# Kernel optimization log

Hardware: AMD Instinct MI355X
Metric: run time of the kernel (lower is better)

Reference implementation:

```python
"""Hybrid bidirectional encoder trunk (1 layer) with parallel, gated token-mixer branches.

Layer:
  x = x + 1/2 * SwiGLU_1(RMSNorm(x))                      (macaron first half-step)
  h = RMSNorm(x)
  [q | k | v | f | g_a | g_b] = h @ W_in                   (single combined input projection)
  y_a = WindowGQA(q, k, v; per-head sink, shared T5 bias) @ W_a   (branch A -> D_MODEL)
  y_b = Re(FFT2_{pos, group-ch}(f)) @ W_b                  (branch B -> D_MODEL)
  x = x + (sigmoid(g_a) * y_a + sigmoid(g_b) * y_b) @ W_out
  x = x + 1/2 * SwiGLU_2(RMSNorm(x))                      (macaron second half-step)
out = RMSNorm_final(x)

Inputs: x (BATCH, SEQ, D_MODEL) float32 plus parameters (layer-stacked with leading DEPTH axis,
except the relative-position bias table which is shared by all layers).
Output: (BATCH, SEQ, D_MODEL).
"""
import jax, jax.numpy as jnp
from jax import lax
import numpy as np

D_MODEL = 1024
BATCH = 8
SEQ = 2048
DEPTH = 1

N_HEADS = 8
N_KV = 2
GQ = N_HEADS // N_KV
HD = 64
Q_WIDTH = N_HEADS * HD
KV_WIDTH = N_KV * HD
WINDOW = 128
BLK = 128
N_FGROUPS = 4
FG_DIM = 128
F_WIDTH = N_FGROUPS * FG_DIM
N_BUCKETS = 32
MAX_DIST = 128
D_FF = 2816
EPS = 1e-6
NEG = -1e30
IN_WIDTH = Q_WIDTH + 2 * KV_WIDTH + F_WIDTH + 2 * D_MODEL


def _rms(x, g):
    xf = x.astype(jnp.float32)
    y = xf * lax.rsqrt(jnp.mean(xf * xf, axis=-1, keepdims=True) + EPS)
    return (y * g.astype(jnp.float32)).astype(x.dtype)


def _swiglu(h, w_up, w_down):
    gate, up = jnp.split(h @ w_up, 2, axis=-1)
    return (jax.nn.silu(gate) * up) @ w_down


def _t5_bucket_and_rel():
    """Static relative offsets (key - query) inside a 3-block key window and their T5 buckets."""
    rel = (np.arange(3 * BLK)[None, :] - BLK) - np.arange(BLK)[:, None]
    half = N_BUCKETS // 2
    max_exact = half // 2
    ret = (rel > 0).astype(np.int32) * half
    n = np.abs(rel)
    n_safe = np.maximum(n, 1).astype(np.float32)
    large = max_exact + (np.log(n_safe / max_exact) / np.log(MAX_DIST / max_exact)
                         * (half - max_exact)).astype(np.int32)
    large = np.minimum(large, half - 1)
    bucket = ret + np.where(n < max_exact, n, large)
    return rel, bucket.astype(np.int32)


def _window_attention(q, k, v, sink, rel_bias):
    B, S = q.shape[0], q.shape[1]
    nb = S // BLK
    qb = q.reshape(B, nb, BLK, N_KV, GQ, HD).astype(jnp.float32)
    pad = ((0, 0), (BLK, BLK), (0, 0))
    kp = jnp.pad(k, pad).reshape(B, nb + 2, BLK, N_KV, HD)
    vp = jnp.pad(v, pad).reshape(B, nb + 2, BLK, N_KV, HD)

    def win(t):
        return jnp.concatenate([t[:, :-2], t[:, 1:-1], t[:, 2:]], axis=2).astype(jnp.float32)

    kw, vw = win(kp), win(vp)
    s = jnp.einsum('bnqkgd,bnjkd->bnkgqj', qb, kw) * (HD ** -0.5)

    rel, bucket = _t5_bucket_and_rel()
    bias = rel_bias.astype(jnp.float32)[bucket]
    bias = jnp.transpose(bias, (2, 0, 1)).reshape(N_KV, GQ, BLK, 3 * BLK)
    key_idx = np.arange(nb)[:, None] * BLK - BLK + np.arange(3 * BLK)[None, :]
    mask = (np.abs(rel) <= WINDOW)[None] & ((key_idx >= 0) & (key_idx < S))[:, None, :]
    mask = jnp.asarray(mask)[None, :, None, None]
    s = jnp.where(mask, s + bias, NEG)

    sk = sink.astype(jnp.float32).reshape(1, 1, N_KV, GQ, 1, 1)
    m = jnp.maximum(s.max(axis=-1, keepdims=True), sk)
    p = jnp.exp(s - m)
    w = p / (p.sum(axis=-1, keepdims=True) + jnp.exp(sk - m))
    o = jnp.einsum('bnkgqj,bnjkd->bnqkgd', w, vw)
    return o.reshape(B, S, Q_WIDTH).astype(q.dtype)


def _fourier_mix(f):
    B, S = f.shape[0], f.shape[1]
    fg = f.astype(jnp.float32).reshape(B, S, N_FGROUPS, FG_DIM)
    y = jnp.fft.fft2(fg, axes=(1, 3), norm="ortho").real
    return y.reshape(B, S, F_WIDTH).astype(f.dtype)


def setup_inputs(seed: int = 0) -> dict:
    key = jax.random.key(seed)
    ks = jax.random.split(key, 20)
    f32 = jnp.float32

    def w(k, shape, fan_in):
        return jax.random.normal(k, shape, f32) * (fan_in ** -0.5)

    def gain(k, shape):
        return 1.0 + 0.02 * jax.random.normal(k, shape, f32)

    return {
        "x": jax.random.normal(ks[0], (BATCH, SEQ, D_MODEL), f32),
        "g_ffn1": gain(ks[1], (DEPTH, D_MODEL)),
        "w_up1": w(ks[2], (DEPTH, D_MODEL, 2 * D_FF), D_MODEL),
        "w_down1": w(ks[3], (DEPTH, D_FF, D_MODEL), D_FF),
        "g_mix": gain(ks[4], (DEPTH, D_MODEL)),
        "w_in": w(ks[5], (DEPTH, D_MODEL, IN_WIDTH), D_MODEL),
        "b_gate": 0.01 * jax.random.normal(ks[6], (DEPTH, 2 * D_MODEL), f32),
        "sink": 0.5 * jax.random.normal(ks[7], (DEPTH, N_HEADS), f32),
        "rel_bias": 0.5 * jax.random.normal(ks[8], (N_BUCKETS, N_HEADS), f32),
        "w_branch_a": w(ks[9], (DEPTH, Q_WIDTH, D_MODEL), Q_WIDTH),
        "w_branch_b": w(ks[10], (DEPTH, F_WIDTH, D_MODEL), F_WIDTH),
        "w_out": w(ks[11], (DEPTH, D_MODEL, D_MODEL), D_MODEL),
        "g_ffn2": gain(ks[12], (DEPTH, D_MODEL)),
        "w_up2": w(ks[13], (DEPTH, D_MODEL, 2 * D_FF), D_MODEL),
        "w_down2": w(ks[14], (DEPTH, D_FF, D_MODEL), D_FF),
        "g_final": gain(ks[15], (D_MODEL,)),
    }


def reference(x, g_ffn1, w_up1, w_down1, g_mix, w_in, b_gate, sink, rel_bias,
              w_branch_a, w_branch_b, w_out, g_ffn2, w_up2, w_down2, g_final):
    o_q = Q_WIDTH
    o_k = o_q + KV_WIDTH
    o_v = o_k + KV_WIDTH
    o_f = o_v + F_WIDTH
    for l in range(DEPTH):
        x = x + 0.5 * _swiglu(_rms(x, g_ffn1[l]), w_up1[l], w_down1[l])
        h = _rms(x, g_mix[l])
        z = h @ w_in[l]
        q, k, v = z[..., :o_q], z[..., o_q:o_k], z[..., o_k:o_v]
        f = z[..., o_v:o_f]
        gates = jax.nn.sigmoid(z[..., o_f:] + b_gate[l])
        gate_a, gate_b = gates[..., :D_MODEL], gates[..., D_MODEL:]
        y_a = _window_attention(q, k, v, sink[l], rel_bias) @ w_branch_a[l]
        y_b = _fourier_mix(f) @ w_branch_b[l]
        x = x + (gate_a * y_a + gate_b * y_b) @ w_out[l]
        x = x + 0.5 * _swiglu(_rms(x, g_ffn2[l]), w_up2[l], w_down2[l])
    return _rms(x, g_final)
```

## Files before the change

### kernel.hip

```cpp
#include <hip/hip_runtime.h>
#include <cstdio>
#include <cstdint>
#include <cmath>

#define LAS __attribute__((address_space(3)))
#define GAS __attribute__((address_space(1)))
typedef unsigned short bf16_t;
typedef short bf16x8 __attribute__((ext_vector_type(8)));
typedef float f32x4 __attribute__((ext_vector_type(4)));
typedef float f32x16 __attribute__((ext_vector_type(16)));
typedef unsigned u32x4 __attribute__((ext_vector_type(4)));
typedef float f32x2_t __attribute__((ext_vector_type(2)));
typedef __bf16 bf16x2_t __attribute__((ext_vector_type(2)));
typedef short s16x4 __attribute__((ext_vector_type(4)));

constexpr int DM = 1024, NB = 8, SEQ = 2048, MTOK = NB * SEQ, DFF = 2816, NUP = 2 * DFF, INW = 3328;
constexpr int KAB = 1536;
constexpr float LOG2E = 1.4426950408889634f;
constexpr float QSCALE = 0.125f * LOG2E;
constexpr float RMS_EPS = 1e-6f;

__device__ __forceinline__ unsigned cvtpk(float lo, float hi) { f32x2_t v = {lo, hi}; bf16x2_t b = __builtin_convertvector(v, bf16x2_t); return __builtin_bit_cast(unsigned, b); }
__device__ __forceinline__ u32x4 pack8(f32x4 a, f32x4 b) { u32x4 w; w.x = cvtpk(a[0], a[1]); w.y = cvtpk(a[2], a[3]); w.z = cvtpk(b[0], b[1]); w.w = cvtpk(b[2], b[3]); return w; }
__device__ __forceinline__ float bf2f(unsigned short h) { return __builtin_bit_cast(float, (unsigned)h << 16); }
// ... 239 lines not shown
        asm volatile("" : "+v"(fr), "+v"(fq));
        const int part = u.pm >> 3, k0 = (u.pm & 7) * 256 + wr * 64 + fr;
#pragma unroll
        for (int ai = 0; ai < 2; ++ai)
#pragma unroll
            for (int m = 0; m < 4; ++m) { const int k = k0 + ai * 128 + m * 16; bf16_t* base = AOPQ + ((size_t)(b * SEQ + k)) * KAB + 512 + part * 128 + wc * 32 + 8 * fq;
#pragma unroll
                for (int bj = 0; bj < 2; ++bj) *(u32x4*)(base + (u.pn * 2 + bj) * 256) = pack8(acc[ai][bj][m][0], acc[ai][bj][m][1]); }
    }
};
struct EpiGate {
    static constexpr bool AFTER_DRAIN = false; static constexpr int MID_T = 8;
    const bf16_t* GATES; bf16_t* MX;
    __device__ __forceinline__ void scale(Acc& acc, const Unit& u, int wr, int wc, int fr, int fq, int goff) const {
        asm volatile("" : "+v"(fr), "+v"(fq));
#pragma unroll
        for (int ai = 0; ai < 2; ++ai)
#pragma unroll
            for (int m = 0; m < 4; ++m) { const int row = u.pm * 256 + ai * 128 + wr * 64 + m * 16 + fr;
#pragma unroll
                for (int bj = 0; bj < 2; ++bj) { const u32x4 w = *(const u32x4*)(GATES + (size_t)row * 2048 + goff + u.pn * 256 + bj * 128 + wc * 32 + 8 * fq);
                    f32x4 s0, s1; s0[0] = __builtin_bit_cast(float, w.x << 16); s0[1] = __builtin_bit_cast(float, w.x & 0xffff0000u); s0[2] = __builtin_bit_cast(float, w.y << 16); s0[3] = __builtin_bit_cast(float, w.y & 0xffff0000u);
                    s1[0] = __builtin_bit_cast(float, w.z << 16); s1[1] = __builtin_bit_cast(float, w.z & 0xffff0000u); s1[2] = __builtin_bit_cast(float, w.w << 16); s1[3] = __builtin_bit_cast(float, w.w & 0xffff0000u);
                    acc[ai][bj][m][0] = acc[ai][bj][m][0] * s0; acc[ai][bj][m][1] = acc[ai][bj][m][1] * s1; }
                asm volatile("" : "+v"(acc[ai][0][m][0]), "+v"(acc[ai][0][m][1]), "+v"(acc[ai][1][m][0]), "+v"(acc[ai][1][m][1]));
                if (m & 1) asm volatile("" ::: "memory"); }
    }
    __device__ __forceinline__ void mid(Acc& acc, const Unit& u, int wr, int wc, int fr, int fq) const { scale(acc, u, wr, wc, fr, fq, 0); }
    __device__ __forceinline__ void operator()(Acc& acc, const Unit& u, int wr, int wc, int fr, int fq) const {
        scale(acc, u, wr, wc, fr, fq, DM);
#pragma unroll
        for (int ai = 0; ai < 2; ++ai)
#pragma unroll
            for (int m = 0; m < 4; ++m) { const int row = u.pm * 256 + ai * 128 + wr * 64 + m * 16 + fr;
#pragma unroll
                for (int bj = 0; bj < 2; ++bj) *(u32x4*)(MX + (size_t)row * DM + u.pn * 256 + bj * 128 + wc * 32 + 8 * fq) = pack8(acc[ai][bj][m][0], acc[ai][bj][m][1]); }
    }
};

namespace att {
constexpr int LDS_K = 0, LDS_V = 49152, LDS_OST = 98304;
__device__ __forceinline__ int crow(int r, int hi) { return (r & 3) + 8 * (r >> 2) + 4 * hi; }
__device__ __forceinline__ int t5_bucket(int rel) {
    const int n = rel < 0 ? -rel : rel; int b;
    if (n < 8) b = n; else if (n < 12) b = 8; else if (n < 16) b = 9; else if (n < 23) b = 10; else if (n < 32) b = 11; else if (n < 46) b = 12; else if (n < 64) b = 13; else if (n < 91) b = 14; else b = 15;
    return b + (rel > 0 ? 16 : 0);
}
__device__ __forceinline__ s16x4 vtr(const LAS unsigned char* p) { typedef short v4i16_t __attribute__((ext_vector_type(4))); return __builtin_bit_cast(s16x4, __builtin_amdgcn_ds_read_tr16_b64_v4i16((LAS v4i16_t*)p)); }
__device__ __forceinline__ unsigned short f2bf(float f) { unsigned u = __builtin_bit_cast(unsigned, f); return (unsigned short)((u + 0x7fffu + ((u >> 16) & 1u)) >> 16); }

__device__ __forceinline__ void attn_unit(LAS unsigned char* ring, LAS float* biasT  , LAS float* wsfAll  , const bf16_t* QKV, bf16_t* AOPQ,
                                          const float* sink, const float* relb, int b, int kvh, int n) {
    const int tid = threadIdx.x, lane = tid & 63, r32 = lane & 31, hi = lane >> 5, wid = __builtin_amdgcn_readfirstlane(tid >> 6);
    for (int t = tid; t < 4 * 257; t += 512) { const int g = t / 257, idx = t - g * 257; biasT[g * 260 + idx] = relb[t5_bucket(idx - 128) * 8 + kvh * 4 + g] * LOG2E; }
    const int tlo = (n == 0) ? 2 : 0, thi = (n == 15) ? 3 : 5;
    const size_t rowb = (size_t)b * SEQ; const int key0 = 128 * (n - 1);
    for (int t = tlo; t <= thi; ++t) {
        const bf16_t* ks = QKV + (rowb + key0 + 64 * t + lane) * 768 + 512 + kvh * 64 + wid * 8;
        __builtin_amdgcn_global_load_lds((const unsigned*)ks, (LAS unsigned*)(ring + LDS_K + t * 8192 + wid * 1024), 16, 0, 0);
        const bf16_t* vs = QKV + (rowb + key0 + 64 * t + 16 * (wid & 3) + (lane >> 2)) * 768 + 640 + kvh * 64 + (wid >> 2) * 32 + (lane & 3) * 8;
        __builtin_amdgcn_global_load_lds((const unsigned*)vs, (LAS unsigned*)(ring + LDS_V + t * 8192 + wid * 1024), 16, 0, 0);
    }
    asm volatile("s_waitcnt vmcnt(0) lgkmcnt(0)" ::: "memory"); __builtin_amdgcn_s_barrier(); asm volatile("" ::: "memory");
    const int g = wid >> 1, h = kvh * 4 + g;
    LAS float* wsf = wsfAll + wid * 64; const LAS float* bT = biasT + g * 260;
    const float sinkl = sink[h] * LOG2E;
    for (int qq = 0; qq < 2; ++qq) {
        const int q0 = (wid & 1) * 64 + 32 * qq, qpos = 128 + q0 + r32;
        const bf16_t* qp = QKV + (rowb + 128 * n + q0 + r32) * 768 + h * 64 + hi * 8;
        bf16x8 qr[4];
#pragma unroll
        for (int d0 = 0; d0 < 4; ++d0) qr[d0] = *(const bf16x8*)(qp + d0 * 16);
        float m_run = sinkl, l_run = hi ? 0.f : 1.f;
        f32x16 o0, o1;
#pragma unroll
        for (int r = 0; r < 16; ++r) { o0[r] = 0.f; o1[r] = 0.f; }
        int t0 = q0 >> 6, t1 = (287 + q0) >> 6; t0 = t0 < tlo ? tlo : t0; t1 = t1 > thi ? thi : t1;
        for (int t = t0; t <= t1; ++t) {
            f32x16 p0, p1;
#pragma unroll
            for (int r = 0; r < 16; ++r) { p0[r] = 0.f; p1[r] = 0.f; }
            const LAS unsigned char* kb = ring + LDS_K + t * 8192 + hi * 1024 + r32 * 16;
#pragma unroll
            for (int d0 = 0; d0 < 4; ++d0) { const bf16x8 k0 = *(const LAS bf16x8*)(kb + d0 * 2048), k1 = *(const LAS bf16x8*)(kb + d0 * 2048 + 512);
                p0 = __builtin_amdgcn_mfma_f32_32x32x16_bf16(k0, qr[d0], p0, 0, 0, 0); p1 = __builtin_amdgcn_mfma_f32_32x32x16_bf16(k1, qr[d0], p1, 0, 0, 0); }
            const int base = 64 * t - qpos + 128;
            float tm = -INFINITY;
#pragma unroll
            for (int r = 0; r < 16; ++r) { const int i0 = base + crow(r, hi), i1 = i0 + 32;
                const int c0 = i0 < 0 ? 0 : (i0 > 256 ? 256 : i0), c1 = i1 < 0 ? 0 : (i1 > 256 ? 256 : i1);
                const float b0 = bT[c0], b1 = bT[c1];
                p0[r] = (i0 >= 0 && i0 <= 256) ? p0[r] + b0 : -INFINITY; p1[r] = (i1 >= 0 && i1 <= 256) ? p1[r] + b1 : -INFINITY;
                tm = fmaxf(tm, fmaxf(p0[r], p1[r])); }
            tm = fmaxf(tm, __shfl_xor(tm, 32));
            const float mn = fmaxf(m_run, tm), alpha = __builtin_amdgcn_exp2f(m_run - mn); m_run = mn;
            float rs = 0.f;
#pragma unroll
            for (int r = 0; r < 16; ++r) { p0[r] = __builtin_amdgcn_exp2f(p0[r] - mn); p1[r] = __builtin_amdgcn_exp2f(p1[r] - mn); rs += p0[r] + p1[r]; }
            l_run = l_run * alpha + rs;
            if (hi == 0) wsf[r32] = alpha;
            asm volatile("s_waitcnt lgkmcnt(0)" ::: "memory");
#pragma unroll
            for (int r = 0; r < 16; ++r) { const float a = wsf[crow(r, hi)]; o0[r] *= a; o1[r] *= a; }
            u32x4 pw[4];
            pw[0] = (u32x4){cvtpk(p0[0], p0[1]), cvtpk(p0[2], p0[3]), cvtpk(p0[4], p0[5]), cvtpk(p0[6], p0[7])};
            pw[1] = (u32x4){cvtpk(p0[8], p0[9]), cvtpk(p0[10], p0[11]), cvtpk(p0[12], p0[13]), cvtpk(p0[14], p0[15])};
            pw[2] = (u32x4){cvtpk(p1[0], p1[1]), cvtpk(p1[2], p1[3]), cvtpk(p1[4], p1[5]), cvtpk(p1[6], p1[7])};
            pw[3] = (u32x4){cvtpk(p1[8], p1[9]), cvtpk(p1[10], p1[11]), cvtpk(p1[12], p1[13]), cvtpk(p1[14], p1[15])};
            const LAS unsigned char* vb = ring + LDS_V + t * 8192 + ((lane >> 4) & 1) * 32 + (lane & 3) * 8 + (4 * hi + ((lane & 15) >> 2)) * 64;
#pragma unroll
            for (int ks = 0; ks < 4; ++ks) {
                const s16x4 l0 = vtr(vb + ks * 1024), h0 = vtr(vb + ks * 1024 + 512), l1 = vtr(vb + 4096 + ks * 1024), h1 = vtr(vb + 4096 + ks * 1024 + 512);
                const bf16x8 v0 = (bf16x8){l0[0], l0[1], l0[2], l0[3], h0[0], h0[1], h0[2], h0[3]}, v1 = (bf16x8){l1[0], l1[1], l1[2], l1[3], h1[0], h1[1], h1[2], h1[3]};
                const bf16x8 pa = __builtin_bit_cast(bf16x8, pw[ks]);
                o0 = __builtin_amdgcn_mfma_f32_32x32x16_bf16(pa, v0, o0, 0, 0, 0); o1 = __builtin_amdgcn_mfma_f32_32x32x16_bf16(pa, v1, o1, 0, 0, 0);
            }
        }
        const float lt = l_run + __shfl_xor(l_run, 32);
        if (hi == 0) wsf[32 + r32] = lt;
        asm volatile("s_waitcnt lgkmcnt(0)" ::: "memory");
        LAS unsigned short* stg = (LAS unsigned short*)(ring + LDS_OST + wid * 4096);
#pragma unroll
        for (int r = 0; r < 16; ++r) { const int orow = crow(r, hi); const float rli = __builtin_amdgcn_rcpf(wsf[32 + orow]);
            stg[orow * 64 + r32] = f2bf(o0[r] * rli); stg[orow * 64 + 32 + r32] = f2bf(o1[r] * rli); }
        asm volatile("s_waitcnt lgkmcnt(0)" ::: "memory");
#pragma unroll
        for (int i = 0; i < 4; ++i) { const int row = i * 8 + (lane >> 3), ch = lane & 7; const u32x4 v = *(const LAS u32x4*)(stg + row * 64 + ch * 8);
            *(u32x4*)(AOPQ + (rowb + 128 * n + q0 + row) * KAB + h * 64 + ch * 8) = v; }
        asm volatile("s_waitcnt lgkmcnt(0)" ::: "memory");
    }
}
}

constexpr size_t MiB = 1u << 20;
constexpr size_t WS_CTL = 0, CTL_ZERO_BYTES = 64 * 1024;
constexpr size_t WS_RS = 256 * 1024;
constexpr size_t RS_BYTES = (size_t)MTOK * 4 * 4;
constexpr size_t WS_WUP1 = 2 * MiB;
constexpr size_t WS_WDN1 = WS_WUP1 + 11 * MiB;
constexpr size_t WS_WIN = WS_WDN1 + 11 * MiB / 2;
constexpr size_t WS_WAB = WS_WIN + 13 * MiB / 2;
constexpr size_t WS_WO = WS_WAB + 3 * MiB;
constexpr size_t WS_WUP2 = WS_WO + 2 * MiB;
constexpr size_t WS_WDN2 = WS_WUP2 + 11 * MiB;
constexpr size_t WS_TM = WS_WDN2 + 11 * MiB / 2;
constexpr size_t WS_XB = WS_TM + 16 * MiB;
constexpr size_t WS_ACT = WS_XB + 32 * MiB;
constexpr size_t WS_AFF = WS_ACT;
constexpr size_t WS_QKV = WS_ACT;
constexpr size_t WS_FT = WS_QKV + 24 * MiB;
constexpr size_t WS_MX = WS_ACT;
constexpr size_t WS_GATES = WS_FT + 16 * MiB;
constexpr size_t WS_AOPQ = WS_GATES + 64 * MiB;
constexpr size_t WS_END = WS_AOPQ + 48 * MiB;
static_assert(WS_END <= 256 * MiB && WS_AFF + 88 * MiB <= WS_END && WS_MX + 32 * MiB <= WS_GATES && WS_RS + 4 * RS_BYTES <= WS_WUP1, "d_ws map");

constexpr int RING_BYTES = 131072, LDSCTL_OFF = RING_BYTES, MISC_OFF = LDSCTL_OFF + 320, BIAS_OFF = LDSCTL_OFF + 512, WSF_OFF = BIAS_OFF + 4 * 260 * 4, LDS_BYTES = 147456;
static_assert(WSF_OFF + 8 * 64 * 4 <= LDS_BYTES, "LDS map");

#define XB_TMO      128
#define XB_XCNT(j)  (256  + 64 * (j))
#define XB_XSUB(j)  (1280 + 64 * (j))
#define XB_XGEN(j)  (2304 + 64 * (j))
#define XB_TOP      3328
#define XB_TOPGEN   3392
#define XCD_BAR_WORDS 3456
#define XB_SPIN_CAP (1u << 18)
__device__ __forceinline__ unsigned xb_ld(unsigned* p)              { return __hip_atomic_load(p, __ATOMIC_RELAXED, __HIP_MEMORY_SCOPE_AGENT); }
__device__ __forceinline__ unsigned xb_add(unsigned* p, unsigned v) { return __hip_atomic_fetch_add(p, v, __ATOMIC_RELAXED, __HIP_MEMORY_SCOPE_AGENT); }
__device__ __forceinline__ unsigned xb_xcc_id() { return (unsigned)__builtin_amdgcn_s_getreg((3 << 11) | 20) & 0xFu; }
#define XB_SPIN(cond, bar) do { unsigned _sp = 0; while (cond) { __builtin_amdgcn_s_sleep(1); \
    if ((++_sp & 255u) == 0u) { if (xb_ld(&(bar)[XB_TMO])) break; if (_sp > XB_SPIN_CAP) { atomicAdd(&(bar)[XB_TMO], 1u); break; } } } } while (0)
struct XcdBarrier { unsigned* bar; unsigned x; volatile LAS unsigned* st; };
__device__ __forceinline__ XcdBarrier xcd_barrier_post(unsigned* bar, volatile LAS unsigned* st) {
    XcdBarrier b; b.bar = bar; b.x = xb_xcc_id(); b.st = st;
    if (threadIdx.x == 0) (void)xb_add(&bar[XB_XCNT(b.x)], 1u);
    return b;
}
__device__ __forceinline__ void xcd_barrier_complete(unsigned* bar, unsigned x, unsigned& nloc, unsigned& nx) {
    const unsigned G = gridDim.x * gridDim.y * gridDim.z;
    unsigned sum, cnt, mine, sp = 0u;
    for (;;) {
        sum = 0u; cnt = 0u; mine = 0u;
#pragma unroll
        for (unsigned j = 0; j < 16; ++j) { const unsigned c = xb_ld(&bar[XB_XCNT(j)]); sum += c; cnt += (c > 0u) ? 1u : 0u; mine = (j == x) ? c : mine; }
        if (sum == G) break;
        __builtin_amdgcn_s_sleep(1);
        if ((++sp & 255u) == 0u) { if (xb_ld(&bar[XB_TMO])) break; if (sp > XB_SPIN_CAP) { atomicAdd(&bar[XB_TMO], 1u); break; } }
    }
    nloc = mine > 0u ? mine : 1u; nx = cnt > 0u ? cnt : 1u;
}
__device__ __forceinline__ void xcd_barrier(const XcdBarrier& b) {
    asm volatile("s_waitcnt vmcnt(0)" ::: "memory");
    __syncthreads();
    if (threadIdx.x == 0) {
        unsigned* bar = b.bar;
        __builtin_amdgcn_s_waitcnt(0);
        unsigned nloc = b.st[0], nx = b.st[1];
        if (nloc == 0u) { xcd_barrier_complete(bar, b.x, nloc, nx); b.st[0] = nloc; b.st[1] = nx; }
        const unsigned old = xb_add(&bar[XB_XSUB(b.x)], 1u);
        const unsigned gen = old / nloc;
        if (old + 1u == (gen + 1u) * nloc) {
            __builtin_amdgcn_fence(__ATOMIC_RELEASE, "agent");
            asm volatile("s_waitcnt vmcnt(0)" ::: "memory");
            const unsigned og = xb_add(&bar[XB_TOP], 1u);
            const unsigned tg = og / nx;
            if (og + 1u == (tg + 1u) * nx) xb_add(&bar[XB_TOPGEN], 1u);
            else XB_SPIN(xb_ld(&bar[XB_TOPGEN]) == tg, bar);
            __builtin_amdgcn_fence(__ATOMIC_ACQUIRE, "agent");
            xb_add(&bar[XB_XGEN(b.x)], 1u);
            asm volatile("s_waitcnt vmcnt(0)" ::: "memory");
        } else {
            XB_SPIN(xb_ld(&bar[XB_XGEN(b.x)]) == gen, bar);
            __builtin_amdgcn_fence(__ATOMIC_ACQUIRE, "agent");
            asm volatile("s_waitcnt vmcnt(0)" ::: "memory");
        }
    }
    __syncthreads();
}

__device__ __forceinline__ float wave_sum(float v) {
#pragma unroll
    for (int o = 1; o < 64; o <<= 1) v += __shfl_xor(v, o);
    return v;
}
__device__ __forceinline__ void transpose_item(const float* W, int ldsrc, int srccol0, int k0, const float* gk, float cs, bf16_t* WT, int ldd, int drow0, LAS float* scr, int lane) {
#pragma unroll 8
    for (int i = 0; i < 32; ++i) { const int kk = 2 * i + (lane >> 5); float v = W[(size_t)(k0 + kk) * ldsrc + srccol0 + (lane & 31)]; if (gk) v *= gk[k0 + kk]; scr[kk * 33 + (lane & 31)] = v * cs; }
    asm volatile("s_waitcnt lgkmcnt(0)" ::: "memory");
    const int c = lane & 7;
#pragma unroll
    for (int j = 0; j < 4; ++j) { const int n = (lane >> 3) + 8 * j; const LAS float* s = scr + (8 * c) * 33 + n;
        u32x4 o; o.x = cvtpk(s[0 * 33], s[1 * 33]); o.y = cvtpk(s[2 * 33], s[3 * 33]); o.z = cvtpk(s[4 * 33], s[5 * 33]); o.w = cvtpk(s[6 * 33], s[7 * 33]);
        *(u32x4*)(WT + (size_t)(drow0 + n) * ldd + k0 + 8 * c) = o; }
    asm volatile("s_waitcnt lgkmcnt(0)" ::: "memory");
}
__device__ __forceinline__ int map_up(int rho) { const int pn = rho >> 8, i = rho & 255; return i < 128 ? 128 * pn + i : DFF + 128 * pn + (i - 128); }
__device__ __forceinline__ int map_in(int rho) { if (rho < 1280) return rho; const int t = (rho - 1280) >> 8, i = (rho - 1280) & 255; return i < 128 ? 1280 + 128 * t + i : 2304 + 128 * t + (i - 128); }

struct Args { const float* in[16]; float* out; unsigned char* ws; };

__global__ void __launch_bounds__(512, 2) mega_fwd(Args args) {
    extern __shared__ __attribute__((aligned(16))) unsigned char lds_raw[];
    LAS unsigned char* lds = (LAS unsigned char*)lds_raw;
    volatile LAS unsigned* MISC = (volatile LAS unsigned*)(lds + MISC_OFF);
    const int tid = threadIdx.x, lane = tid & 63, wave = __builtin_amdgcn_readfirstlane(tid >> 6);
    const int G = gridDim.x, bx = blockIdx.x;
    const int vcu = (G % 8 == 0) ? (bx % 8) * (G / 8) + bx / 8 : bx;
    unsigned char* ws = args.ws;
    unsigned* ctl = (unsigned*)(ws + WS_CTL);
    const float* x = args.in[0]; const float* g_ffn1 = args.in[1]; const float* w_up1 = args.in[2]; const float* w_dn1 = args.in[3]; const float* g_mix = args.in[4]; const float* w_in = args.in[5];
    const float* b_gate = args.in[6]; const float* sink = args.in[7]; const float* rel_bias = args.in[8]; const float* w_a = args.in[9]; const float* w_b = args.in[10]; const float* w_o = args.in[11];
    const float* g_ffn2 = args.in[12]; const float* w_up2 = args.in[13]; const float* w_dn2 = args.in[14]; const float* g_final = args.in[15];
    float* out = args.out;
    bf16_t* Wup1 = (bf16_t*)(ws + WS_WUP1); bf16_t* Wdn1 = (bf16_t*)(ws + WS_WDN1); bf16_t* Win = (bf16_t*)(ws + WS_WIN); bf16_t* Wab = (bf16_t*)(ws + WS_WAB); bf16_t* Wo = (bf16_t*)(ws + WS_WO);
    bf16_t* Wup2 = (bf16_t*)(ws + WS_WUP2); bf16_t* Wdn2 = (bf16_t*)(ws + WS_WDN2); bf16_t* Tm = (bf16_t*)(ws + WS_TM); bf16_t* XB = (bf16_t*)(ws + WS_XB);
    bf16_t* AFF = (bf16_t*)(ws + WS_AFF); bf16_t* QKV = (bf16_t*)(ws + WS_QKV); bf16_t* FT = (bf16_t*)(ws + WS_FT); bf16_t* MX = (bf16_t*)(ws + WS_MX); bf16_t* GATES = (bf16_t*)(ws + WS_GATES); bf16_t* AOPQ = (bf16_t*)(ws + WS_AOPQ);
    float* RS0 = (float*)(ws + WS_RS); float* RS1 = (float*)(ws + WS_RS + RS_BYTES); float* RS2 = (float*)(ws + WS_RS + 2 * RS_BYTES); float* RS3 = (float*)(ws + WS_RS + 3 * RS_BYTES);

    for (int u = tid; u < (LDS_BYTES - LDSCTL_OFF) / 4; u += 512) ((LAS unsigned*)(lds + LDSCTL_OFF))[u] = 0u;
    __syncthreads();
    XcdBarrier bar = xcd_barrier_post(ctl + 1024, MISC + 8);
#define GRID_BAR() xcd_barrier(bar)
#ifndef ONLY
#define PH(n) if (true)
#else
#define PH(n) if ((n) == ONLY)
#endif

    PH(0) {
        const int gw = vcu * 8 + wave, NGW = G * 8;
        LAS float* cosT = (LAS float*)(lds + 8 * 8448);
        for (int j = tid; j < 2048; j += 512) cosT[j] = cospif((float)j * (1.0f / 1024.0f));
        __syncthreads();
        LAS float* scr = (LAS float*)(lds + wave * 8448);
        constexpr int I_UP = 16 * (NUP / 32), I_DN = (DFF / 64) * (DM / 32), I_IN = 16 * (INW / 32), I_A = 8 * 32, I_O = 16 * 32;
        constexpr int NITEMS = 2 * I_UP + 2 * I_DN + I_IN + I_A + I_O;
        for (int it = gw; it < NITEMS; it += NGW) {
            int r = it;
            if (r < 2 * I_UP) { const int second = r >= I_UP; if (second) r -= I_UP; const int nb = r % (NUP / 32), kb = r / (NUP / 32);
                transpose_item(second ? w_up2 : w_up1, NUP, map_up(32 * nb), 64 * kb, second ? g_ffn2 : g_ffn1, 1.0f, second ? Wup2 : Wup1, DM, 32 * nb, scr, lane); continue; }
            r -= 2 * I_UP;
            if (r < 2 * I_DN) { const int second = r >= I_DN; if (second) r -= I_DN; const int nb = r % 32, kb = r / 32;
                transpose_item(second ? w_dn2 : w_dn1, DM, 32 * nb, 64 * kb, nullptr, 1.0f, second ? Wdn2 : Wdn1, DFF, 32 * nb, scr, lane); continue; }
            r -= 2 * I_DN;
            if (r < I_IN) { const int nb = r % (INW / 32), kb = r / (INW / 32);
                transpose_item(w_in, INW, map_in(32 * nb), 64 * kb, g_mix, (32 * nb < 512) ? QSCALE : 1.0f, Win, DM, 32 * nb, scr, lane); continue; }
            r -= I_IN;
            if (r < I_A) { const int nb = r % 32, kb = r / 32; transpose_item(w_a, DM, 32 * nb, 64 * kb, nullptr, 1.0f, Wab, KAB, 32 * nb, scr, lane); continue; }
            r -= I_A;
            { const int nb = r % 32, kb = r / 32; transpose_item(w_o, DM, 32 * nb, 64 * kb, nullptr, 1.0f, Wo, DM, 32 * nb, scr, lane); }
        }
        for (int gt = vcu * 512 + tid; gt < 1024 * 128; gt += G * 512) {
            const int n = gt & 1023, kg = gt >> 10, g = kg >> 5, j0 = (8 * kg) & 255, part = j0 >> 7, c0 = j0 & 127;
            float a8[8];
#pragma unroll
            for (int e = 0; e < 8; ++e) a8[e] = 0.f;
            for (int cp = 0; cp < 128; ++cp) { const float w = w_b[(size_t)(g * 128 + cp) * DM + n];
#pragma unroll
                for (int e = 0; e < 8; ++e) { const int ph = ((c0 + e) * cp) & 127; const float tw = part ? -cosT[(16 * ph - 512) & 2047] : cosT[16 * ph]; a8[e] += w * tw; } }
            const float sc = 0.08838834764831845f;
            u32x4 o; o.x = cvtpk(a8[0] * sc, a8[1] * sc); o.y = cvtpk(a8[2] * sc, a8[3] * sc); o.z = cvtpk(a8[4] * sc, a8[5] * sc); o.w = cvtpk(a8[6] * sc, a8[7] * sc);
            *(u32x4*)(Wab + (size_t)n * KAB + 512 + 8 * kg) = o;
        }
        for (int idx = vcu * 512 + tid; idx < 4096 * 256; idx += G * 512) {
            const int rT = idx >> 8, s0 = (idx & 255) * 8, part = rT >> 11, k = rT & 2047; const float sc = 0.022097086912079608f;
            float v[8];
#pragma unroll
            for (int e = 0; e < 8; ++e) { const int ph = (k * (s0 + e)) & 2047; v[e] = cosT[part ? ((ph - 512) & 2047) : ph] * sc; }
            u32x4 o; o.x = cvtpk(v[0], v[1]); o.y = cvtpk(v[2], v[3]); o.z = cvtpk(v[4], v[5]); o.w = cvtpk(v[6], v[7]);
            *(u32x4*)(Tm + (size_t)rT * SEQ + s0) = o;
        }
        for (int m = gw; m < MTOK; m += NGW) {
            const f32x4* xr = (const f32x4*)(x + (size_t)m * DM) + lane; f32x4 v[4]; float s = 0.f;
#pragma unroll
            for (int j = 0; j < 4; ++j) { v[j] = xr[64 * j]; s += (v[j][0] * v[j][0] + v[j][1] * v[j][1]) + (v[j][2] * v[j][2] + v[j][3] * v[j][3]); }
            s = wave_sum(s);
            unsigned long long* o8 = (unsigned long long*)(XB + (size_t)m * DM) + lane;
#pragma unroll
            for (int j = 0; j < 4; ++j) o8[64 * j] = (unsigned long long)cvtpk(v[j][0], v[j][1]) | ((unsigned long long)cvtpk(v[j][2], v[j][3]) << 32);
            if (lane == 0) *(f32x4*)(RS0 + (size_t)m * 4) = (f32x4){s, 0.f, 0.f, 0.f};
        }
    }
    GRID_BAR();

    PH(1) { SchedPlain S; S.T.init(MTOK, NUP, G, bx); S.A = (const char*)XB; S.Bt = (const char*)Wup1; S.tA = (size_t)256 * DM * 2; S.tB = (size_t)256 * DM * 2;
      EpiSwiGLU E{RS0, AFF}; pg8::gemm_phase<EpiSwiGLU, SchedPlain, true>(lds, pg8::GemmP{DM, DM, DM}, S, E); }
    GRID_BAR();
    PH(2) { SchedPlain S; S.T.init(MTOK, DM, G, bx); S.A = (const char*)AFF; S.Bt = (const char*)Wdn1; S.tA = (size_t)256 * DFF * 2; S.tB = (size_t)256 * DFF * 2;
      EpiResid E{x, out, XB, RS1, 0.5f}; pg8::gemm_phase<EpiResid, SchedPlain, false>(lds, pg8::GemmP{DFF, DFF, DFF}, S, E); }
    GRID_BAR();
    PH(3) { SchedWin S; S.T.init(MTOK, INW, G, bx); S.X = (const char*)XB; S.W = (const char*)Win; S.tX = (size_t)256 * DM * 2; S.tW = (size_t)256 * DM * 2;
      EpiWin E{RS1, b_gate, QKV, FT, GATES}; pg8::gemm_phase<EpiWin, SchedWin, true>(lds, pg8::GemmP{DM, DM, DM}, S, E); }
    GRID_BAR();
    PH(4) { const int b = bx & 7, j = bx >> 3;
      { SchedOne S; S.u0 = Unit{j >> 1, j & 1}; S.A = (const char*)(Tm + (size_t)(j >> 1) * 256 * SEQ); S.Bt = (const char*)(FT + ((size_t)b * 512 + (size_t)(j & 1) * 256) * SEQ);
        EpiDft E{AOPQ, b}; pg8::gemm_phase<EpiDft, SchedOne, false>(lds, pg8::GemmP{SEQ, SEQ, SEQ}, S, E); }
      att::attn_unit(lds, (LAS float*)(lds + BIAS_OFF), (LAS float*)(lds + WSF_OFF), QKV, AOPQ, sink, rel_bias, b, j & 1, j >> 1);
    }
    GRID_BAR();
    PH(5) { SchedPlain S; S.T.init(MTOK, DM, G, bx); S.A = (const char*)AOPQ; S.Bt = (const char*)Wab; S.tA = (size_t)256 * KAB * 2; S.tB = (size_t)256 * KAB * 2;
      EpiGate E{GATES, MX}; pg8::gemm_phase<EpiGate, SchedPlain, false>(lds, pg8::GemmP{KAB, KAB, KAB}, S, E); }
    GRID_BAR();
    PH(6) { SchedPlain S; S.T.init(MTOK, DM, G, bx); S.A = (const char*)MX; S.Bt = (const char*)Wo; S.tA = (size_t)256 * DM * 2; S.tB = (size_t)256 * DM * 2;
      EpiResid E{out, out, XB, RS2, 1.0f}; pg8::gemm_phase<EpiResid, SchedPlain, false>(lds, pg8::GemmP{DM, DM, DM}, S, E); }
    GRID_BAR();
    PH(7) { SchedPlain S; S.T.init(MTOK, NUP, G, bx); S.A = (const char*)XB; S.Bt = (const char*)Wup2; S.tA = (size_t)256 * DM * 2; S.tB = (size_t)256 * DM * 2;
      EpiSwiGLU E{RS2, AFF}; pg8::gemm_phase<EpiSwiGLU, SchedPlain, true>(lds, pg8::GemmP{DM, DM, DM}, S, E); }
    GRID_BAR();
    PH(8) { SchedPlain S; S.T.init(MTOK, DM, G, bx); S.A = (const char*)AFF; S.Bt = (const char*)Wdn2; S.tA = (size_t)256 * DFF * 2; S.tB = (size_t)256 * DFF * 2;
      EpiResid E{out, out, nullptr, RS3, 0.5f}; pg8::gemm_phase<EpiResid, SchedPlain, false>(lds, pg8::GemmP{DFF, DFF, DFF}, S, E); }
    GRID_BAR();
    PH(9) { const int gw = vcu * 8 + wave, NGW = G * 8;
      f32x4 gv[4];
#pragma unroll
      for (int j = 0; j < 4; ++j) gv[j] = ((const f32x4*)g_final)[lane + 64 * j];
      for (int m = gw; m < MTOK; m += NGW) { const float r = row_rinv(RS3, m); f32x4* xr = (f32x4*)(out + (size_t)m * DM) + lane;
#pragma unroll
          for (int j = 0; j < 4; ++j) xr[64 * j] = xr[64 * j] * gv[j] * r; }
    }
}

extern "C" void kernel_launch(void* const* d_in, const int* in_sizes, int n_in, void* d_out, int out_size, void* d_ws, size_t ws_size, hipStream_t stream) {
    static int grid = 0;
    if (grid == 0) {
        if (n_in != 16 || in_sizes[0] != MTOK * DM || out_size != MTOK * DM || ws_size < WS_END) { fprintf(stderr, "kernel_launch: unexpected shapes (n_in %d, ws %zu)\n", n_in, ws_size); grid = -1; return; }
        int dev = 0, cus = 0, per_cu = 0;
        if (hipGetDevice(&dev) != hipSuccess || hipDeviceGetAttribute(&cus, hipDeviceAttributeMultiprocessorCount, dev) != hipSuccess) { grid = -1; return; }
        if (hipFuncSetAttribute((const void*)mega_fwd, hipFuncAttributeMaxDynamicSharedMemorySize, LDS_BYTES) != hipSuccess) { fprintf(stderr, "kernel_launch: hipFuncSetAttribute failed\n"); grid = -1; return; }
        if (hipOccupancyMaxActiveBlocksPerMultiprocessor(&per_cu, (const void*)mega_fwd, 512, LDS_BYTES) != hipSuccess || per_cu < 1) { fprintf(stderr, "kernel_launch: occupancy query says %d\n", per_cu); }
        (void)hipGetLastError();
        grid = cus;
        if (grid != 256) { fprintf(stderr, "kernel_launch: needs 256 CUs, device has %d\n", cus); grid = -1; return; }
    }
    if (grid < 0) return;
    if (hipMemsetAsync((char*)d_ws + WS_CTL, 0, CTL_ZERO_BYTES, stream) != hipSuccess) return;
    Args a{};
    for (int i = 0; i < 16; ++i) a.in[i] = (const float*)d_in[i];
    a.out = (float*)d_out; a.ws = (unsigned char*)d_ws;
    hipLaunchKernelGGL(mega_fwd, dim3(grid), dim3(512), LDS_BYTES, stream, a);
}
```

Baseline: 1.043 ms.

## Software-pipeline weight transposes, tabulate DFT twiddles, and split residual stream buffer

Result: faster. 976.8 us (-6.3%).

```diff
diff --git a/kernel.hip b/kernel.hip
--- a/kernel.hip
+++ b/kernel.hip
@@ -415,8 +415,10 @@
 constexpr size_t WS_MX = WS_ACT;
 constexpr size_t WS_GATES = WS_FT + 16 * MiB;
 constexpr size_t WS_AOPQ = WS_GATES + 64 * MiB;
+constexpr size_t WS_X2 = WS_ACT + 88 * MiB;
 constexpr size_t WS_END = WS_AOPQ + 48 * MiB;
 static_assert(WS_END <= 256 * MiB && WS_AFF + 88 * MiB <= WS_END && WS_MX + 32 * MiB <= WS_GATES && WS_RS + 4 * RS_BYTES <= WS_WUP1, "d_ws map");
+static_assert(WS_X2 + 64 * MiB <= WS_END && WS_X2 >= WS_MX + 32 * MiB, "X2 placement");
 
 constexpr int RING_BYTES = 131072, LDSCTL_OFF = RING_BYTES, MISC_OFF = LDSCTL_OFF + 320, BIAS_OFF = LDSCTL_OFF + 512, WSF_OFF = BIAS_OFF + 4 * 260 * 4, LDS_BYTES = 147456;
 static_assert(WSF_OFF + 8 * 64 * 4 <= LDS_BYTES, "LDS map");
@@ -519,52 +521,114 @@
     bf16_t* Wup1 = (bf16_t*)(ws + WS_WUP1); bf16_t* Wdn1 = (bf16_t*)(ws + WS_WDN1); bf16_t* Win = (bf16_t*)(ws + WS_WIN); bf16_t* Wab = (bf16_t*)(ws + WS_WAB); bf16_t* Wo = (bf16_t*)(ws + WS_WO);
     bf16_t* Wup2 = (bf16_t*)(ws + WS_WUP2); bf16_t* Wdn2 = (bf16_t*)(ws + WS_WDN2); bf16_t* Tm = (bf16_t*)(ws + WS_TM); bf16_t* XB = (bf16_t*)(ws + WS_XB);
     bf16_t* AFF = (bf16_t*)(ws + WS_AFF); bf16_t* QKV = (bf16_t*)(ws + WS_QKV); bf16_t* FT = (bf16_t*)(ws + WS_FT); bf16_t* MX = (bf16_t*)(ws + WS_MX); bf16_t* GATES = (bf16_t*)(ws + WS_GATES); bf16_t* AOPQ = (bf16_t*)(ws + WS_AOPQ);
-    float* RS0 = (float*)(ws + WS_RS); float* RS1 = (float*)(ws + WS_RS + RS_BYTES); float* RS2 = (float*)(ws + WS_RS + 2 * RS_BYTES); float* RS3 = (float*)(ws + WS_RS + 3 * RS_BYTES);
+    float* RS0 = (float*)(ws + WS_RS); float* RS1 = (float*)(ws + WS_RS + RS_BYTES); float* RS2 = (float*)(ws + WS_RS + 2 * RS_BYTES); float* RS3 = (float*)(ws + WS_RS + 3 * RS_BYTES); float* X2 = (float*)(ws + WS_X2);
 
     for (int u = tid; u < (LDS_BYTES - LDSCTL_OFF) / 4; u += 512) ((LAS unsigned*)(lds + LDSCTL_OFF))[u] = 0u;
     __syncthreads();
     XcdBarrier bar = xcd_barrier_post(ctl + 1024, MISC + 8);
 #define GRID_BAR() xcd_barrier(bar)
-#ifndef ONLY
-#define PH(n) if (true)
-#else
-#define PH(n) if ((n) == ONLY)
+#ifndef REPEAT
+#define REPEAT -1
 #endif
+#ifndef NREP
+#define NREP 2
+#endif
+#define PH(n) for (int rep_ = 0; rep_ < ((n) == REPEAT ? NREP : 1); ++rep_)
 
     PH(0) {
         const int gw = vcu * 8 + wave, NGW = G * 8;
         LAS float* cosT = (LAS float*)(lds + 8 * 8448);
         for (int j = tid; j < 2048; j += 512) cosT[j] = cospif((float)j * (1.0f / 1024.0f));
         __syncthreads();
-        LAS float* scr = (LAS float*)(lds + wave * 8448);
-        constexpr int I_UP = 16 * (NUP / 32), I_DN = (DFF / 64) * (DM / 32), I_IN = 16 * (INW / 32), I_A = 8 * 32, I_O = 16 * 32;
-        constexpr int NITEMS = 2 * I_UP + 2 * I_DN + I_IN + I_A + I_O;
-        for (int it = gw; it < NITEMS; it += NGW) {
-            int r = it;
-            if (r < 2 * I_UP) { const int second = r >= I_UP; if (second) r -= I_UP; const int nb = r % (NUP / 32), kb = r / (NUP / 32);
-                transpose_item(second ? w_up2 : w_up1, NUP, map_up(32 * nb), 64 * kb, second ? g_ffn2 : g_ffn1, 1.0f, second ? Wup2 : Wup1, DM, 32 * nb, scr, lane); continue; }
-            r -= 2 * I_UP;
-            if (r < 2 * I_DN) { const int second = r >= I_DN; if (second) r -= I_DN; const int nb = r % 32, kb = r / 32;
-                transpose_item(second ? w_dn2 : w_dn1, DM, 32 * nb, 64 * kb, nullptr, 1.0f, second ? Wdn2 : Wdn1, DFF, 32 * nb, scr, lane); continue; }
-            r -= 2 * I_DN;
-            if (r < I_IN) { const int nb = r % (INW / 32), kb = r / (INW / 32);
-                transpose_item(w_in, INW, map_in(32 * nb), 64 * kb, g_mix, (32 * nb < 512) ? QSCALE : 1.0f, Win, DM, 32 * nb, scr, lane); continue; }
-            r -= I_IN;
-            if (r < I_A) { const int nb = r % 32, kb = r / 32; transpose_item(w_a, DM, 32 * nb, 64 * kb, nullptr, 1.0f, Wab, KAB, 32 * nb, scr, lane); continue; }
-            r -= I_A;
-            { const int nb = r % 32, kb = r / 32; transpose_item(w_o, DM, 32 * nb, 64 * kb, nullptr, 1.0f, Wo, DM, 32 * nb, scr, lane); }
+        {
+            LAS float* scr = (LAS float*)(lds + wave * 8448);
+            constexpr int I_UP = 16 * (NUP / 32), I_DN = (DFF / 64) * (DM / 32), I_IN = 16 * (INW / 32), I_A = 8 * 32, I_O = 16 * 32;
+            constexpr int NITEMS = 2 * I_UP + 2 * I_DN + I_IN + I_A + I_O;
+            const int kr = lane >> 3, c4 = lane & 7;
+            struct TI { const float* src; const float* gk; bf16_t* dst; int ldsrc, ldd, k0; float cs; };
+            auto decode = [&](int it, TI& t) {
+                int r = it;
+                if (r < 2 * I_UP) { const int second = r >= I_UP; if (second) r -= I_UP; const int nb = r % (NUP / 32), kb = r / (NUP / 32);
+                    t.src = (second ? w_up2 : w_up1) + map_up(32 * nb); t.ldsrc = NUP; t.gk = second ? g_ffn2 : g_ffn1; t.cs = 1.0f; t.dst = (second ? Wup2 : Wup1) + (size_t)(32 * nb) * DM; t.ldd = DM; t.k0 = 64 * kb; return; }
+                r -= 2 * I_UP;
+                if (r < 2 * I_DN) { const int second = r >= I_DN; if (second) r -= I_DN; const int nb = r % 32, kb = r / 32;
+                    t.src = (second ? w_dn2 : w_dn1) + 32 * nb; t.ldsrc = DM; t.gk = nullptr; t.cs = 1.0f; t.dst = (second ? Wdn2 : Wdn1) + (size_t)(32 * nb) * DFF; t.ldd = DFF; t.k0 = 64 * kb; return; }
+                r -= 2 * I_DN;
+                if (r < I_IN) { const int nb = r % (INW / 32), kb = r / (INW / 32);
+                    t.src = w_in + map_in(32 * nb); t.ldsrc = INW; t.gk = g_mix; t.cs = (32 * nb < 512) ? QSCALE : 1.0f; t.dst = Win + (size_t)(32 * nb) * DM; t.ldd = DM; t.k0 = 64 * kb; return; }
+                r -= I_IN;
+                if (r < I_A) { const int nb = r % 32, kb = r / 32; t.src = w_a + 32 * nb; t.ldsrc = DM; t.gk = nullptr; t.cs = 1.0f; t.dst = Wab + (size_t)(32 * nb) * KAB; t.ldd = KAB; t.k0 = 64 * kb; return; }
+                r -= I_A;
+                { const int nb = r % 32, kb = r / 32; t.src = w_o + 32 * nb; t.ldsrc = DM; t.gk = nullptr; t.cs = 1.0f; t.dst = Wo + (size_t)(32 * nb) * DM; t.ldd = DM; t.k0 = 64 * kb; }
+            };
+            f32x4 cur[8], nxt[8]; float gc[8], gn[8];
+            TI tc, tn;
+            int it = gw;
+            if (it < NITEMS) { decode(it, tc);
+#pragma unroll
+                for (int i = 0; i < 8; ++i) { const int k = tc.k0 + 8 * i + kr; cur[i] = *(const f32x4*)(tc.src + (size_t)k * tc.ldsrc + 4 * c4); gc[i] = tc.gk ? tc.gk[k] : 1.0f; } }
+            while (it < NITEMS) {
+                const int itn = it + NGW; const bool hn = itn < NITEMS;
+                if (hn) { decode(itn, tn);
+#pragma unroll
+                    for (int i = 0; i < 8; ++i) { const int k = tn.k0 + 8 * i + kr; nxt[i] = *(const f32x4*)(tn.src + (size_t)k * tn.ldsrc + 4 * c4); gn[i] = tn.gk ? tn.gk[k] : 1.0f; } }
+#pragma unroll
+                for (int i = 0; i < 8; ++i) { const float sc = gc[i] * tc.cs; LAS float* p = scr + (8 * i + kr) * 33 + 4 * c4; p[0] = cur[i][0] * sc; p[1] = cur[i][1] * sc; p[2] = cur[i][2] * sc; p[3] = cur[i][3] * sc; }
+                asm volatile("s_waitcnt lgkmcnt(0)" ::: "memory");
+                { const int c = lane & 7;
+#pragma unroll
+                  for (int j = 0; j < 4; ++j) { const int n = (lane >> 3) + 8 * j; const LAS float* s = scr + (8 * c) * 33 + n;
+                      u32x4 o; o.x = cvtpk(s[0 * 33], s[1 * 33]); o.y = cvtpk(s[2 * 33], s[3 * 33]); o.z = cvtpk(s[4 * 33], s[5 * 33]); o.w = cvtpk(s[6 * 33], s[7 * 33]);
+                      *(u32x4*)(tc.dst + (size_t)n * tc.ldd + tc.k0 + 8 * c) = o; } }
+                asm volatile("s_waitcnt lgkmcnt(0)" ::: "memory");
+                if (hn) { tc = tn;
+#pragma unroll
+                    for (int i = 0; i < 8; ++i) { cur[i] = nxt[i]; gc[i] = gn[i]; } }
+                it = itn;
+            }
         }
-        for (int gt = vcu * 512 + tid; gt < 1024 * 128; gt += G * 512) {
-            const int n = gt & 1023, kg = gt >> 10, g = kg >> 5, j0 = (8 * kg) & 255, part = j0 >> 7, c0 = j0 & 127;
-            float a8[8];
-#pragma unroll
-            for (int e = 0; e < 8; ++e) a8[e] = 0.f;
-            for (int cp = 0; cp < 128; ++cp) { const float w = w_b[(size_t)(g * 128 + cp) * DM + n];
-#pragma unroll
-                for (int e = 0; e < 8; ++e) { const int ph = ((c0 + e) * cp) & 127; const float tw = part ? -cosT[(16 * ph - 512) & 2047] : cosT[16 * ph]; a8[e] += w * tw; } }
-            const float sc = 0.08838834764831845f;
-            u32x4 o; o.x = cvtpk(a8[0] * sc, a8[1] * sc); o.y = cvtpk(a8[2] * sc, a8[3] * sc); o.z = cvtpk(a8[4] * sc, a8[5] * sc); o.w = cvtpk(a8[6] * sc, a8[7] * sc);
-            *(u32x4*)(Wab + (size_t)n * KAB + 512 + 8 * kg) = o;
+        {
+            f32x4 v[4], w[4]; int m = gw;
+            if (m < MTOK) { const f32x4* xr = (const f32x4*)(x + (size_t)m * DM) + lane;
+#pragma unroll
+                for (int j = 0; j < 4; ++j) v[j] = xr[64 * j]; }
+            while (m < MTOK) {
+                const int mn = m + NGW;
+                if (mn < MTOK) { const f32x4* xr = (const f32x4*)(x + (size_t)mn * DM) + lane;
+#pragma unroll
+                    for (int j = 0; j < 4; ++j) w[j] = xr[64 * j]; }
+                float s = 0.f;
+#pragma unroll
+                for (int j = 0; j < 4; ++j) s += (v[j][0] * v[j][0] + v[j][1] * v[j][1]) + (v[j][2] * v[j][2] + v[j][3] * v[j][3]);
+                s = wave_sum(s);
+                unsigned long long* o8 = (unsigned long long*)(XB + (size_t)m * DM) + lane;
+#pragma unroll
+                for (int j = 0; j < 4; ++j) o8[64 * j] = (unsigned long long)cvtpk(v[j][0], v[j][1]) | ((unsigned long long)cvtpk(v[j][2], v[j][3]) << 32);
+                if (lane == 0) *(f32x4*)(RS0 + (size_t)m * 4) = (f32x4){s, 0.f, 0.f, 0.f};
+#pragma unroll
+                for (int j = 0; j < 4; ++j) v[j] = w[j];
+                m = mn;
+            }
+        }
+        {
+            LAS float* tab = (LAS float*)(lds + 8 * 8448 + 8192 + wave * 4096);
+            for (int item = gw; item < 2048; item += NGW) {
+                const int kg = item >> 4, ng = item & 15, g = kg >> 5, j0 = (8 * kg) & 255, part = j0 >> 7, c0 = j0 & 127, n = 64 * ng + lane;
+#pragma unroll
+                for (int i = 0; i < 16; ++i) { const int idx = lane + 64 * i, cp = idx >> 3, e = idx & 7, ph = ((c0 + e) * cp) & 127; tab[idx] = part ? -cosT[(16 * ph - 512) & 2047] : cosT[16 * ph]; }
+                asm volatile("s_waitcnt lgkmcnt(0)" ::: "memory");
+                float a8[8];
+#pragma unroll
+                for (int e = 0; e < 8; ++e) a8[e] = 0.f;
+                const float* wp = w_b + (size_t)(g * 128) * DM + n;
+#pragma unroll 8
+                for (int cp = 0; cp < 128; ++cp) { const float w = wp[(size_t)cp * DM]; const f32x4 t0 = *(const LAS f32x4*)(tab + cp * 8), t1 = *(const LAS f32x4*)(tab + cp * 8 + 4);
+                    a8[0] += w * t0[0]; a8[1] += w * t0[1]; a8[2] += w * t0[2]; a8[3] += w * t0[3]; a8[4] += w * t1[0]; a8[5] += w * t1[1]; a8[6] += w * t1[2]; a8[7] += w * t1[3]; }
+                const float sc = 0.08838834764831845f;
+                u32x4 o; o.x = cvtpk(a8[0] * sc, a8[1] * sc); o.y = cvtpk(a8[2] * sc, a8[3] * sc); o.z = cvtpk(a8[4] * sc, a8[5] * sc); o.w = cvtpk(a8[6] * sc, a8[7] * sc);
+                *(u32x4*)(Wab + (size_t)n * KAB + 512 + 8 * kg) = o;
+                asm volatile("s_waitcnt lgkmcnt(0)" ::: "memory");
+            }
         }
         for (int idx = vcu * 512 + tid; idx < 4096 * 256; idx += G * 512) {
             const int rT = idx >> 8, s0 = (idx & 255) * 8, part = rT >> 11, k = rT & 2047; const float sc = 0.022097086912079608f;
@@ -574,16 +638,7 @@
             u32x4 o; o.x = cvtpk(v[0], v[1]); o.y = cvtpk(v[2], v[3]); o.z = cvtpk(v[4], v[5]); o.w = cvtpk(v[6], v[7]);
             *(u32x4*)(Tm + (size_t)rT * SEQ + s0) = o;
         }
-        for (int m = gw; m < MTOK; m += NGW) {
-            const f32x4* xr = (const f32x4*)(x + (size_t)m * DM) + lane; f32x4 v[4]; float s = 0.f;
-#pragma unroll
-            for (int j = 0; j < 4; ++j) { v[j] = xr[64 * j]; s += (v[j][0] * v[j][0] + v[j][1] * v[j][1]) + (v[j][2] * v[j][2] + v[j][3] * v[j][3]); }
-            s = wave_sum(s);
-            unsigned long long* o8 = (unsigned long long*)(XB + (size_t)m * DM) + lane;
-#pragma unroll
-            for (int j = 0; j < 4; ++j) o8[64 * j] = (unsigned long long)cvtpk(v[j][0], v[j][1]) | ((unsigned long long)cvtpk(v[j][2], v[j][3]) << 32);
-            if (lane == 0) *(f32x4*)(RS0 + (size_t)m * 4) = (f32x4){s, 0.f, 0.f, 0.f};
-        }
+        __syncthreads();
     }
     GRID_BAR();
 
@@ -596,23 +651,24 @@
     PH(3) { SchedWin S; S.T.init(MTOK, INW, G, bx); S.X = (const char*)XB; S.W = (const char*)Win; S.tX = (size_t)256 * DM * 2; S.tW = (size_t)256 * DM * 2;
       EpiWin E{RS1, b_gate, QKV, FT, GATES}; pg8::gemm_phase<EpiWin, SchedWin, true>(lds, pg8::GemmP{DM, DM, DM}, S, E); }
     GRID_BAR();
-    PH(4) { const int b = bx & 7, j = bx >> 3;
-      { SchedOne S; S.u0 = Unit{j >> 1, j & 1}; S.A = (const char*)(Tm + (size_t)(j >> 1) * 256 * SEQ); S.Bt = (const char*)(FT + ((size_t)b * 512 + (size_t)(j & 1) * 256) * SEQ);
+    { const int b = bx & 7, j = bx >> 3;
+      PH(41) { SchedOne S; S.u0 = Unit{j >> 1, j & 1}; S.A = (const char*)(Tm + (size_t)(j >> 1) * 256 * SEQ); S.Bt = (const char*)(FT + ((size_t)b * 512 + (size_t)(j & 1) * 256) * SEQ);
         EpiDft E{AOPQ, b}; pg8::gemm_phase<EpiDft, SchedOne, false>(lds, pg8::GemmP{SEQ, SEQ, SEQ}, S, E); }
-      att::attn_unit(lds, (LAS float*)(lds + BIAS_OFF), (LAS float*)(lds + WSF_OFF), QKV, AOPQ, sink, rel_bias, b, j & 1, j >> 1);
+      PH(42) { att::attn_unit(lds, (LAS float*)(lds + BIAS_OFF), (LAS float*)(lds + WSF_OFF), QKV, AOPQ, sink, rel_bias, b, j & 1, j >> 1);
+        asm volatile("s_waitcnt lgkmcnt(0)" ::: "memory"); __builtin_amdgcn_s_barrier(); }
     }
     GRID_BAR();
     PH(5) { SchedPlain S; S.T.init(MTOK, DM, G, bx); S.A = (const char*)AOPQ; S.Bt = (const char*)Wab; S.tA = (size_t)256 * KAB * 2; S.tB = (size_t)256 * KAB * 2;
       EpiGate E{GATES, MX}; pg8::gemm_phase<EpiGate, SchedPlain, false>(lds, pg8::GemmP{KAB, KAB, KAB}, S, E); }
     GRID_BAR();
     PH(6) { SchedPlain S; S.T.init(MTOK, DM, G, bx); S.A = (const char*)MX; S.Bt = (const char*)Wo; S.tA = (size_t)256 * DM * 2; S.tB = (size_t)256 * DM * 2;
-      EpiResid E{out, out, XB, RS2, 1.0f}; pg8::gemm_phase<EpiResid, SchedPlain, false>(lds, pg8::GemmP{DM, DM, DM}, S, E); }
+      EpiResid E{out, X2, XB, RS2, 1.0f}; pg8::gemm_phase<EpiResid, SchedPlain, false>(lds, pg8::GemmP{DM, DM, DM}, S, E); }
     GRID_BAR();
     PH(7) { SchedPlain S; S.T.init(MTOK, NUP, G, bx); S.A = (const char*)XB; S.Bt = (const char*)Wup2; S.tA = (size_t)256 * DM * 2; S.tB = (size_t)256 * DM * 2;
       EpiSwiGLU E{RS2, AFF}; pg8::gemm_phase<EpiSwiGLU, SchedPlain, true>(lds, pg8::GemmP{DM, DM, DM}, S, E); }
     GRID_BAR();
     PH(8) { SchedPlain S; S.T.init(MTOK, DM, G, bx); S.A = (const char*)AFF; S.Bt = (const char*)Wdn2; S.tA = (size_t)256 * DFF * 2; S.tB = (size_t)256 * DFF * 2;
-      EpiResid E{out, out, nullptr, RS3, 0.5f}; pg8::gemm_phase<EpiResid, SchedPlain, false>(lds, pg8::GemmP{DFF, DFF, DFF}, S, E); }
+      EpiResid E{X2, out, nullptr, RS3, 0.5f}; pg8::gemm_phase<EpiResid, SchedPlain, false>(lds, pg8::GemmP{DFF, DFF, DFF}, S, E); }
     GRID_BAR();
     PH(9) { const int gw = vcu * 8 + wave, NGW = G * 8;
       f32x4 gv[4];
```
